# Kernel tuning notes

Measured on AMD Instinct MI355X. Metric: run time of the kernel, lower is better.

## Reference

```python
import math
import jax
import jax.numpy as jnp
from jax import lax

D_MODEL = 1024
BATCH = 1
SEQ = 16384
DEPTH = 4
DEC_BATCH = 32
DEC_SEQ = 64

CHUNK = 64
EPS = 1e-6
N_BRANCH = 3
D_FF = 4 * D_MODEL

A_HEADS = 4
A_DK = 128
A_DV = 128
A_KW = A_HEADS * A_DK
A_VW = A_HEADS * A_DV
A_BLOCK = 32

B_WIDTH = 512
B_BLOCKS = 8
B_BW = B_WIDTH // B_BLOCKS
B_CONV = 4
RG_C = 8.0

C_HEADS = 4
C_DK = 128
C_DV = 128
C_KW = C_HEADS * C_DK
C_VW = C_HEADS * C_DV
C_QKV = 2 * C_KW + C_VW
C_CONV = 4
C_BLOCK = CHUNK

IN_SIZES = (A_KW, A_KW, A_VW, A_VW, B_WIDTH, B_WIDTH, C_QKV, C_VW, C_HEADS, C_HEADS, N_BRANCH * D_MODEL)
D_IN = 2 * A_KW + 2 * A_VW + 2 * B_WIDTH + C_QKV + C_VW + 2 * C_HEADS + N_BRANCH * D_MODEL


def split_points():
    pts, acc = [], 0
    for s in IN_SIZES[:-1]:
        acc += s
        pts.append(acc)
    return pts


def rms_norm(x, w):
    xf = x.astype(jnp.float32)
    y = xf * lax.rsqrt(jnp.mean(xf * xf, axis=-1, keepdims=True) + EPS)
    return (y * w.astype(jnp.float32)).astype(x.dtype)


def l2_norm(x):
    return x * lax.rsqrt(jnp.sum(x * x, axis=-1, keepdims=True) + EPS)


def causal_dwconv(x, prev, w):
    width = w.shape[0]
    t = x.shape[1]
    xp = jnp.concatenate([prev.astype(x.dtype), x], axis=1)
    y = xp[:, 0:t] * w[0]
    for j in range(1, width):
        y = y + xp[:, j:j + t] * w[j]
    return y, xp[:, t:]


def to_blocks(a, block):
    b, t = a.shape[:2]
    n = -(-t // block)
    a = jnp.pad(a, [(0, 0), (0, n * block - t)] + [(0, 0)] * (a.ndim - 2))
    a = a.reshape((b, n, block) + a.shape[2:])
    perm = (1, 0, 3, 2) + tuple(range(4, a.ndim))
    return a.transpose(perm)


def from_blocks(o, t):
    n, b, h, l, d = o.shape
    return o.transpose(1, 0, 3, 2, 4).reshape(b, n * l, h, d)[:, :t]


def hgrn2_core(q, k, v, logf, s0):
    t = q.shape[1]
    qb, kb, vb, gb = (to_blocks(a, A_BLOCK) for a in (q, k, v, logf))
    incl = jnp.tril(jnp.ones((A_BLOCK, A_BLOCK), dtype=bool))

    def step(s, inp):
        q_i, k_i, v_i, g_i = inp
        b = jnp.cumsum(g_i, axis=2)
        diff = b[:, :, :, None, :] - b[:, :, None, :, :]
        decay = jnp.exp(jnp.where(incl[:, :, None], diff, -jnp.inf))
        attn = jnp.einsum('bhtk,bhsk,bhtsk->bhts', q_i, k_i, decay)
        o = jnp.einsum('bhts,bhsv->bhtv', attn, v_i) + jnp.einsum('bhtk,bhkv->bhtv', q_i * jnp.exp(b), s)
        b_last = b[:, :, -1:, :]
        s = jnp.exp(b_last)[:, :, 0, :, None] * s + jnp.einsum('bhsk,bhsv->bhkv', k_i * jnp.exp(b_last - b), v_i)
        return s, o

    s, o = lax.scan(step, s0.astype(jnp.float32), (qb, kb, vb, gb))
    return from_blocks(o, t), s


def gdn_core(q, k, v, g, beta, s0):
    t = q.shape[1]
    qb, kb, vb = (to_blocks(a, C_BLOCK) for a in (q, k, v))
    gb, bb = to_blocks(g, C_BLOCK), to_blocks(beta, C_BLOCK)
    gc = jnp.cumsum(gb, axis=-1)
    incl = jnp.tril(jnp.ones((C_BLOCK, C_BLOCK), dtype=bool))
    strict = jnp.tril(jnp.ones((C_BLOCK, C_BLOCK), dtype=bool), -1)
    decay = jnp.exp(jnp.where(incl, gc[..., :, None] - gc[..., None, :], -jnp.inf))
    k_beta = kb * bb[..., None]
    a_mat = jnp.where(strict, jnp.einsum('nbhtk,nbhsk->nbhts', k_beta, kb) * decay, 0.0)
    eye = jnp.eye(C_BLOCK, dtype=jnp.float32)
    t_mat = lax.linalg.triangular_solve(eye + a_mat, jnp.broadcast_to(eye, a_mat.shape),
                                        left_side=True, lower=True, unit_diagonal=True)
    u = jnp.einsum('nbhts,nbhsv->nbhtv', t_mat, vb * bb[..., None])
    w = jnp.einsum('nbhts,nbhsk->nbhtk', t_mat, k_beta * jnp.exp(gc)[..., None])
    qk = jnp.where(incl, jnp.einsum('nbhtk,nbhsk->nbhts', qb, kb) * decay, 0.0)

    def step(s, inp):
        q_i, k_i, u_i, w_i, g_i, qk_i = inp
        v_new = u_i - jnp.einsum('bhtk,bhkv->bhtv', w_i, s)
        o = (jnp.einsum('bhtk,bhkv->bhtv', q_i * jnp.exp(g_i)[..., None], s)
             + jnp.einsum('bhts,bhsv->bhtv', qk_i, v_new))
        g_last = g_i[..., -1:]
        s = (s * jnp.exp(g_last)[..., None]
             + jnp.einsum('bhtk,bhtv->bhkv', k_i * jnp.exp(g_last - g_i)[..., None], v_new))
        return s, o

    s, o = lax.scan(step, s0.astype(jnp.float32), (qb, kb, u, w, gc, qk))
    return from_blocks(o, t), s


def rg_lru(x, h0, w_a, b_a, w_x, b_x, lam, first):
    f32 = jnp.float32
    b, t, _ = x.shape
    xf = x.astype(f32)
    xb = xf.reshape(b, t, B_BLOCKS, B_BW)
    r = jax.nn.sigmoid(jnp.einsum('btnc,ncd->btnd', xb, w_a.astype(f32)).reshape(b, t, B_WIDTH) + b_a.astype(f32))
    i = jax.nn.sigmoid(jnp.einsum('btnc,ncd->btnd', xb, w_x.astype(f32)).reshape(b, t, B_WIDTH) + b_x.astype(f32))
    log_a = -RG_C * r * jax.nn.softplus(-lam.astype(f32))
    a = jnp.exp(log_a)
    mult = jnp.sqrt(-jnp.expm1(2.0 * log_a))
    if first:
        mult = mult.at[:, 0].set(1.0)
    u = mult * i * xf
    u = u.at[:, 0].add(a[:, 0] * h0.astype(f32))

    def combine(e1, e2):
        return e1[0] * e2[0], e2[0] * e1[1] + e2[1]

    _, h = lax.associative_scan(combine, (a, u), axis=1)
    return h, h[:, -1]


def trunk_layer(x, states, p, lb, first):
    f32 = jnp.float32
    s_a, h_b, conv_b, s_c, conv_c = states
    bsz, t, _ = x.shape
    h = rms_norm(x, p['pre_mix'])
    z = h @ p['w_in']
    (za_q, za_f, za_i, za_g, zb_x, zb_g, zc_qkv, zc_g, zc_beta, zc_alpha, z_merge) = jnp.split(z, split_points(), axis=-1)

    qa = jax.nn.silu(za_q.astype(f32)).reshape(bsz, t, A_HEADS, A_DK)
    zf = za_f.astype(f32)
    lbf = lb.astype(f32)
    logf = jnp.logaddexp(jnp.log(lbf), jnp.log1p(-lbf) + jax.nn.log_sigmoid(zf))
    ka = (1.0 - lbf) * jax.nn.sigmoid(-zf)
    va = za_i.astype(f32).reshape(bsz, t, A_HEADS, A_DV)
    oa, s_a_new = hgrn2_core(qa, ka.reshape(bsz, t, A_HEADS, A_DK), va, logf.reshape(bsz, t, A_HEADS, A_DK), s_a)
    oa = rms_norm(oa, p['a_norm']) * jax.nn.silu(za_g.astype(f32)).reshape(bsz, t, A_HEADS, A_DV)
    oa = oa.reshape(bsz, t, A_VW).astype(x.dtype)

    xb_c, conv_b_new = causal_dwconv(zb_x, conv_b, p['b_conv_w'])
    xb_c = xb_c + p['b_conv_b']
    hb, h_b_new = rg_lru(xb_c, h_b, p['b_gate_a_w'], p['b_gate_a_b'], p['b_gate_x_w'], p['b_gate_x_b'], p['b_lambda'], first)
    ob = (jax.nn.gelu(zb_g.astype(f32)) * hb).astype(x.dtype)

    qkv, conv_c_new = causal_dwconv(zc_qkv, conv_c, p['c_conv_w'])
    qkv = jax.nn.silu(qkv.astype(f32))
    qc, kc, vc = jnp.split(qkv, [C_KW, 2 * C_KW], axis=-1)
    qc = l2_norm(qc.reshape(bsz, t, C_HEADS, C_DK)) * (C_DK ** -0.5)
    kc = l2_norm(kc.reshape(bsz, t, C_HEADS, C_DK))
    vc = vc.reshape(bsz, t, C_HEADS, C_DV)
    beta = jax.nn.sigmoid(zc_beta.astype(f32))
    gdec = -jnp.exp(p['c_a_log'].astype(f32)) * jax.nn.softplus(zc_alpha.astype(f32) + p['c_dt_bias'].astype(f32))
    oc, s_c_new = gdn_core(qc, kc, vc, gdec, beta, s_c)
    oc = rms_norm(oc, p['c_norm']) * jax.nn.silu(zc_g.astype(f32)).reshape(bsz, t, C_HEADS, C_DV)
    oc = oc.reshape(bsz, t, C_VW).astype(x.dtype)

    gates = jax.nn.sigmoid(z_merge.astype(f32)).reshape(bsz, t, N_BRANCH, D_MODEL).astype(x.dtype)
    merged = (gates[:, :, 0] * (oa @ p['w_br_a']) + gates[:, :, 1] * (ob @ p['w_br_b'])
              + gates[:, :, 2] * (oc @ p['w_br_c']))
    x = x + rms_norm(merged @ p['w_out'], p['post_mix'])

    h2 = rms_norm(x, p['pre_mlp'])
    m = jnp.square(jax.nn.relu(h2 @ p['w_up'])) @ p['w_down']
    x = x + rms_norm(m, p['post_mlp'])
    new = (s_a_new, h_b_new, conv_b_new, s_c_new, conv_c_new)
    return x, tuple(n.astype(o.dtype) for n, o in zip(new, states))


def setup_inputs(seed: int = 0) -> dict:
    key = jax.random.key(seed)
    ks = jax.random.split(key, 32)
    f32 = jnp.float32

    def nrm(k, shape, scale):
        return scale * jax.random.normal(k, shape, f32)

    def gain(k, shape):
        return 1.0 + 0.02 * jax.random.normal(k, shape, f32)

    u = jax.random.uniform(ks[20], (DEPTH, B_WIDTH), f32, 0.9, 0.999)
    a_base = u ** (1.0 / RG_C)
    b_lambda = jnp.log(a_base) - jnp.log1p(-a_base)
    c_a_log = jnp.log(jax.random.uniform(ks[22], (DEPTH, C_HEADS), f32, 1.0, 16.0))
    dt = jnp.exp(jax.random.uniform(ks[23], (DEPTH, C_HEADS), f32, math.log(1e-3), math.log(1e-1)))
    c_dt_bias = dt + jnp.log(-jnp.expm1(-dt))
    return {
        'x_prompt': nrm(ks[0], (BATCH, SEQ, D_MODEL), 1.0),
        'x_sample': nrm(ks[1], (DEC_BATCH, DEC_SEQ, D_MODEL), 1.0),
        'state_hgrn': nrm(ks[2], (DEPTH, DEC_BATCH, A_HEADS, A_DK, A_DV), 0.5),
        'state_rglru': nrm(ks[3], (DEPTH, DEC_BATCH, B_WIDTH), 0.5),
        'state_rglru_conv': nrm(ks[4], (DEPTH, DEC_BATCH, B_CONV - 1, B_WIDTH), 1.0),
        'state_gdn': nrm(ks[5], (DEPTH, DEC_BATCH, C_HEADS, C_DK, C_DV), 0.1),
        'state_gdn_conv': nrm(ks[6], (DEPTH, DEC_BATCH, C_CONV - 1, C_QKV), 1.0),
        'lb_raw': nrm(ks[7], (DEPTH, A_KW), 0.1),
        'norm_pre_mix': gain(ks[8], (DEPTH, D_MODEL)),
        'norm_post_mix': gain(ks[9], (DEPTH, D_MODEL)),
        'norm_pre_mlp': gain(ks[10], (DEPTH, D_MODEL)),
        'norm_post_mlp': gain(ks[11], (DEPTH, D_MODEL)),
        'w_in': nrm(ks[12], (DEPTH, D_MODEL, D_IN), D_MODEL ** -0.5),
        'a_norm': gain(ks[13], (DEPTH, A_DV)),
        'b_conv_w': nrm(ks[14], (DEPTH, B_CONV, B_WIDTH), 0.5),
        'b_conv_b': nrm(ks[15], (DEPTH, B_WIDTH), 0.01),
        'b_gate_a_w': nrm(ks[16], (DEPTH, B_BLOCKS, B_BW, B_BW), B_BW ** -0.5),
        'b_gate_a_b': nrm(ks[17], (DEPTH, B_WIDTH), 0.01),
        'b_gate_x_w': nrm(ks[18], (DEPTH, B_BLOCKS, B_BW, B_BW), B_BW ** -0.5),
        'b_gate_x_b': nrm(ks[19], (DEPTH, B_WIDTH), 0.01),
# ... rest of the reference not shown
```

## Files before the change

kernel.hip:

```cpp
#include <hip/hip_runtime.h>
#include <hip/hip_cooperative_groups.h>
#include <cstdio>
namespace cg = cooperative_groups;

#ifndef MULTI_LAUNCH
#define MULTI_LAUNCH 0
#endif

typedef unsigned short u16;
typedef __attribute__((ext_vector_type(8))) short bf16x8;
typedef __attribute__((ext_vector_type(4))) float f32x4;
typedef __attribute__((ext_vector_type(4))) unsigned int u32x4;

constexpr int D = 1024, NTOK = 18432, TP = 16384, NCHUNK = 288, DEPTH = 4, DFF = 4096;
constexpr int DIN = 8200, ZS = 8320;
constexpr int ZA_Q = 0, ZA_F = 512, ZA_I = 1024, ZA_G = 1536, ZB_X = 2048, ZB_G = 2560, ZC_Q = 3072, ZC_V = 4096,
              ZC_G = 4608, ZC_BETA = 5120, ZC_ALPHA = 5124, Z_MERGE = 5128;
constexpr float EPS = 1e-6f;

constexpr size_t O_YP = 0, O_YS = 16777216, O_PH = 18874368, O_PR = 19136512, O_PRC = 19138560, O_PG = 19144704,
                 O_PGC = 19406848, O_SH = 19425280, O_SR = 27813888, O_SRC = 27879424, O_SG = 28076032, O_SGC = 36464640;

constexpr size_t WS_Z = 0;
constexpr size_t WS_WB = WS_Z + (size_t)NTOK * ZS * 2;
// ... 1 lines not shown
                 WB_DN = WB_UP + 4096 * 1024, WB_END = WB_DN + 4096 * 1024;
constexpr size_t WS_G = WS_WB + WB_END * 2;
constexpr size_t G_U = 0, G_W = (size_t)NTOK * 512, G_QP = 2 * G_W, G_KPT = 3 * G_W, G_QK = 4 * G_W, G_END = 4 * G_W + (size_t)NTOK * 256;
constexpr size_t WS_H = WS_G, WS_Y = WS_G + (size_t)NTOK * 1024 * 2;
constexpr size_t WS_HKPT = WS_G + G_END * 2;
constexpr size_t WS_HQK = WS_HKPT + (size_t)NTOK * 512 * 2;
constexpr size_t WS_HDA = WS_HQK + (size_t)NTOK * 256 * 2;
constexpr size_t WS_GGL = WS_HDA + (size_t)NCHUNK * 512 * 4;
constexpr size_t WS_RLA = WS_GGL + 8192;
constexpr size_t WS_RU = WS_RLA + (size_t)NTOK * 512 * 2;
constexpr size_t WS_RAGG = WS_RU + (size_t)NTOK * 512 * 2;
constexpr size_t WS_BAR = WS_RAGG + (size_t)NCHUNK * 512 * 8;
constexpr size_t WS_HS = WS_BAR + 16384;
constexpr size_t WS_HD = WS_HS + (size_t)15 * 4 * 16384 * 4;
constexpr size_t WS_GB = WS_HD + (size_t)15 * 4 * 128 * 4;
constexpr size_t WS_GP = WS_GB + (size_t)15 * 4 * 16384 * 4;
constexpr size_t WS_END = WS_GP + (size_t)15 * 4 * 16384 * 2;

struct Params {
  const float *x_prompt, *x_sample, *st_hgrn, *st_rglru, *st_rglru_conv, *st_gdn, *st_gdn_conv, *lb_raw, *n_pre_mix,
      *n_post_mix, *n_pre_mlp, *n_post_mlp, *w_in, *a_norm, *b_conv_w, *b_conv_b, *b_ga_w, *b_ga_b, *b_gx_w, *b_gx_b,
      *b_lambda, *c_conv_w, *c_a_log, *c_dt_bias, *c_norm, *w_br_a, *w_br_b, *w_br_c, *w_out, *w_up, *w_down;
  float* out;
  char* ws;
};

__device__ __forceinline__ u16 f2bf(float f) {
  unsigned u = __float_as_uint(f);
  u += 0x7fffu + ((u >> 16) & 1u);
  return (u16)(u >> 16);
}
__device__ __forceinline__ float bf2f(u16 h) { return __uint_as_float(((unsigned)h) << 16); }
__device__ __forceinline__ float sigm(float x) { return 1.f / (1.f + __expf(-x)); }
__device__ __forceinline__ float silu(float x) { return x * sigm(x); }
__device__ __forceinline__ float softplus(float x) { return fmaxf(x, 0.f) + __logf(1.f + __expf(-fabsf(x))); }
__device__ __forceinline__ float gelu_t(float x) {
  const float u = 1.5957691216f * (x + 0.044715f * x * x * x);
  return x * sigm(u);
}
__device__ __forceinline__ unsigned pack2(float a, float b) { return (unsigned)f2bf(a) | ((unsigned)f2bf(b) << 16); }

template <class T> __device__ __forceinline__ T* opq(T* x) { asm volatile("" : "+s"(x)); return x; }
#define OPAQUE_TID(t) int t = threadIdx.x; asm volatile("" : "+v"(t))

template <int K>
__device__ __forceinline__ f32x4 mma_lds_(int lane, const u16* a, int lda, const u16* b, int ldb, f32x4 acc) {
  const int r = lane & 15, q = lane >> 4;
  const u16* pa = a + r * lda + q * 8;
  const u16* pb = b + r * ldb + q * 8;
#pragma unroll
  for (int k = 0; k < K; k += 32) {
    bf16x8 af = *(const bf16x8*)(pa + k);
    bf16x8 bf = *(const bf16x8*)(pb + k);
    acc = __builtin_amdgcn_mfma_f32_16x16x32_bf16(af, bf, acc, 0, 0, 0);
  }
  return acc;
}

constexpr int BM = 128, BK = 64, LDT = 72;
constexpr int SMEM_BYTES = 75776;

template <int NJ>
__device__ __forceinline__ void gemm_tile(u16* smem, const u16* __restrict__ A, int lda, const u16* __restrict__ Bt,
                                          int ldb, int K, int m0, int n0, f32x4 (&acc)[4][NJ]) {
  OPAQUE_TID(tid);
  const int lane = tid & 63, wid = tid >> 6, wr = wid >> 1, wc = wid & 1, fr = lane & 15, fq = lane >> 4;
#pragma unroll
  for (int i = 0; i < 4; i++)
#pragma unroll
    for (int j = 0; j < NJ; j++) acc[i][j] = (f32x4){0.f, 0.f, 0.f, 0.f};
  const int lrow = tid >> 3, lc8 = (tid & 7) * 8;
  const u16* ga = A + (size_t)(m0 + lrow) * lda + lc8;
  const u16* gb = Bt + (size_t)(n0 + lrow) * ldb + lc8;
  u32x4 ra[4], rb[NJ];
#pragma unroll
  for (int i = 0; i < 4; i++) {
    ra[i] = *(const u32x4*)(ga + (size_t)i * 32 * lda);
    if (i < NJ) rb[i] = *(const u32x4*)(gb + (size_t)i * 32 * ldb);
  }
#pragma unroll
  for (int i = 0; i < 4; i++) {
    *(u32x4*)(smem + (lrow + i * 32) * LDT + lc8) = ra[i];
    if (i < NJ) *(u32x4*)(smem + BM * LDT + (lrow + i * 32) * LDT + lc8) = rb[i];
  }
  __syncthreads();
  const int nk = K / BK;
  for (int kt = 0; kt < nk; kt++) {
    const int cur = kt & 1;
    const bool more = (kt + 1 < nk);
    if (more) {
      ga += BK; gb += BK;
#pragma unroll
      for (int i = 0; i < 4; i++) {
        ra[i] = *(const u32x4*)(ga + (size_t)i * 32 * lda);
        if (i < NJ) rb[i] = *(const u32x4*)(gb + (size_t)i * 32 * ldb);
      }
    }
    const u16* a = smem + cur * 2 * BM * LDT + (wr * 64 + fr) * LDT + fq * 8;
    const u16* b = smem + cur * 2 * BM * LDT + BM * LDT + (wc * 16 * NJ + fr) * LDT + fq * 8;
#pragma unroll
    for (int ks = 0; ks < 2; ks++) {
      bf16x8 af[4], bf[NJ];
#pragma unroll
      for (int i = 0; i < 4; i++) {
        af[i] = *(const bf16x8*)(a + i * 16 * LDT + ks * 32);
        if (i < NJ) bf[i] = *(const bf16x8*)(b + i * 16 * LDT + ks * 32);
      }
#pragma unroll
      for (int i = 0; i < 4; i++)
#pragma unroll
        for (int j = 0; j < NJ; j++) acc[i][j] = __builtin_amdgcn_mfma_f32_16x16x32_bf16(af[i], bf[j], acc[i][j], 0, 0, 0);
    }
    if (more) {
      u16* sa = smem + (cur ^ 1) * 2 * BM * LDT;
#pragma unroll
      for (int i = 0; i < 4; i++) {
        *(u32x4*)(sa + (lrow + i * 32) * LDT + lc8) = ra[i];
        if (i < NJ) *(u32x4*)(sa + BM * LDT + (lrow + i * 32) * LDT + lc8) = rb[i];
      }
    }
    __syncthreads();
  }
}

__device__ __forceinline__ void tile_coords(int tile, int NT, int& mt, int& nt) {
  const int band = tile / (8 * NT), within = tile % (8 * NT);
  mt = band * 8 + (within & 7);
  nt = within >> 3;
}

__device__ __forceinline__ void gemm_phase(u16* smem, const u16* A, int lda, const u16* Bt, int ldb, int N, int K, u16* C, int ldc, int EPI) {
  const int NT = N / 128, MT = NTOK / 128;
  OPAQUE_TID(tid);
  const int lane = tid & 63, wid = tid >> 6, wr = wid >> 1, wc = wid & 1, fr = lane & 15, fq = lane >> 4;
  for (int tile = blockIdx.x; tile < MT * NT; tile += gridDim.x) {
    int mt, nt;
    tile_coords(tile, NT, mt, nt);
    f32x4 acc[4][4];
    gemm_tile<4>(smem, A, lda, Bt, ldb, K, mt * 128, nt * 128, acc);
#pragma unroll
    for (int i = 0; i < 4; i++)
#pragma unroll
      for (int j = 0; j < 4; j++)
#pragma unroll
        for (int e = 0; e < 4; e++) {
          const int row = mt * 128 + wr * 64 + i * 16 + fq * 4 + e, col = nt * 128 + wc * 64 + j * 16 + fr;
          float v = acc[i][j][e];
          if (EPI == 1) { v = fmaxf(v, 0.f); v = v * v; }
          C[(size_t)row * ldc + col] = f2bf(v);
        }
  }
}

constexpr int BMB = 288, LDB_ = 40, STG = (BMB + 128) * LDB_;
__device__ __forceinline__ void gemm_big_phase(u16* smem, const u16* __restrict__ A, int lda, const u16* __restrict__ Bt, int ldb,
                                               int N, int K, u16* C, int ldc, int EPI) {
  const int NT = N / 128, MT = NTOK / BMB;
  OPAQUE_TID(tid);
  const int lane = tid & 63, wid = tid >> 6, wr = wid >> 1, wc = wid & 1, fr = lane & 15, fq = lane >> 4;
  const int lrow = tid >> 2, lc8 = (tid & 3) * 8;
  const int nmc = (NT + 7) >> 3;
  const bool xcd_order = (gridDim.x == 512);
  const int nwork = xcd_order ? 8 * nmc * 64 : MT * NT;
  for (int w = blockIdx.x; w < nwork; w += gridDim.x) {
    int mt, nt;
    if (xcd_order) {
      const int q = (w >> 9) * 8 + (w & 7), slot = (w >> 3) & 63;
      mt = (q & 7) * 8 + (slot & 7); nt = (q >> 3) * 8 + (slot >> 3);
      if (nt >= NT) continue;
    } else {
      tile_coords(w, NT, mt, nt);
    }
    const int m0 = mt * BMB, n0 = nt * 128;
    f32x4 acc[9][4];
#pragma unroll
    for (int i = 0; i < 9; i++)
#pragma unroll
      for (int j = 0; j < 4; j++) acc[i][j] = (f32x4){0.f, 0.f, 0.f, 0.f};
    const u16* ga = A + (size_t)(m0 + lrow) * lda + lc8;
    const u16* gb = Bt + (size_t)(n0 + lrow) * ldb + lc8;
    u32x4 ra[5], rb[2];
#pragma unroll
    for (int i = 0; i < 4; i++) ra[i] = *(const u32x4*)(ga + (size_t)i * 64 * lda);
    if (tid < 128) ra[4] = *(const u32x4*)(ga + (size_t)256 * lda);
#pragma unroll
    for (int i = 0; i < 2; i++) rb[i] = *(const u32x4*)(gb + (size_t)i * 64 * ldb);
#pragma unroll
    for (int i = 0; i < 4; i++) *(u32x4*)(smem + (lrow + i * 64) * LDB_ + lc8) = ra[i];
    if (tid < 128) *(u32x4*)(smem + (lrow + 256) * LDB_ + lc8) = ra[4];
#pragma unroll
    for (int i = 0; i < 2; i++) *(u32x4*)(smem + (BMB + lrow + i * 64) * LDB_ + lc8) = rb[i];
    __syncthreads();
    const int nk = K / 32;
    for (int kt = 0; kt < nk; kt++) {
      const int cur = kt & 1;
      const bool more = (kt + 1 < nk);
      if (more) {
        ga += 32; gb += 32;
#pragma unroll
        for (int i = 0; i < 4; i++) ra[i] = *(const u32x4*)(ga + (size_t)i * 64 * lda);
        if (tid < 128) ra[4] = *(const u32x4*)(ga + (size_t)256 * lda);
#pragma unroll
        for (int i = 0; i < 2; i++) rb[i] = *(const u32x4*)(gb + (size_t)i * 64 * ldb);
      }
      const u16* a = smem + cur * STG + (wr * 144 + fr) * LDB_ + fq * 8;
      const u16* b = smem + cur * STG + (BMB + wc * 64 + fr) * LDB_ + fq * 8;
      bf16x8 bf[4];
#pragma unroll
      for (int j = 0; j < 4; j++) bf[j] = *(const bf16x8*)(b + j * 16 * LDB_);
#pragma unroll
      for (int i = 0; i < 9; i++) {
        const bf16x8 af = *(const bf16x8*)(a + i * 16 * LDB_);
#pragma unroll
        for (int j = 0; j < 4; j++) acc[i][j] = __builtin_amdgcn_mfma_f32_16x16x32_bf16(af, bf[j], acc[i][j], 0, 0, 0);
      }
      if (more) {
        u16* sa = smem + (cur ^ 1) * STG;
#pragma unroll
        for (int i = 0; i < 4; i++) *(u32x4*)(sa + (lrow + i * 64) * LDB_ + lc8) = ra[i];
        if (tid < 128) *(u32x4*)(sa + (lrow + 256) * LDB_ + lc8) = ra[4];
#pragma unroll
        for (int i = 0; i < 2; i++) *(u32x4*)(sa + (BMB + lrow + i * 64) * LDB_ + lc8) = rb[i];
      }
      __syncthreads();
    }
    {
      u16* scr = smem + STG + wid * 16 * 72;
#pragma unroll
      for (int i = 0; i < 9; i++) {
#pragma unroll
        for (int j = 0; j < 4; j++)
#pragma unroll
          for (int e = 0; e < 4; e++) {
            float v = acc[i][j][e];
            if (EPI == 1) { v = fmaxf(v, 0.f); v = v * v; }
            scr[(fq * 4 + e) * 72 + j * 16 + fr] = f2bf(v);
          }
#pragma unroll
        for (int h = 0; h < 2; h++) {
          const int rr = h * 8 + (lane >> 3), cc = (lane & 7) * 8;
          const u32x4 v = *(const u32x4*)(scr + rr * 72 + cc);
          *(u32x4*)(C + (size_t)(m0 + wr * 144 + i * 16 + rr) * ldc + n0 + wc * 64 + cc) = v;
        }
      }
    }
  }
}

__device__ __forceinline__ void merge_phase(u16* smem, const Params& p) {
  const u16* z = (const u16*)(p.ws + WS_Z);
  const u16* wb = (const u16*)(p.ws + WS_WB) + WB_BR;
  const u16* ru = (const u16*)(p.ws + WS_RU);
  u16* H = (u16*)(p.ws + WS_H);
  const int NT = 8, MT = NTOK / 128;
  OPAQUE_TID(tid);
  const int lane = tid & 63, wid = tid >> 6, wr = wid >> 1, wc = wid & 1, fr = lane & 15, fq = lane >> 4;
  const int lrow = tid >> 3, lc8 = (tid & 7) * 8;
  for (int tile = blockIdx.x; tile < MT * NT; tile += gridDim.x) {
    int mt, nt;
    tile_coords(tile, NT, mt, nt);
    const int m0 = mt * 128, n0 = nt * 128;
    f32x4 tot[4][4], acc[4][4];
#pragma unroll
    for (int i = 0; i < 4; i++)
#pragma unroll
      for (int j = 0; j < 4; j++) { tot[i][j] = (f32x4){0.f, 0.f, 0.f, 0.f}; acc[i][j] = tot[i][j]; }
    u32x4 ra[4], rb[4];
    unsigned gv[4][4][2];
#define MG_LOAD(it_) do { \
      const int sg_ = (it_) >> 3, kk_ = (it_) & 7; \
      const u16* A_ = (sg_ == 0) ? z + ZA_I : (sg_ == 1) ? ru : z + ZC_V; \
      const int lda_ = (sg_ == 1) ? 512 : ZS; \
      const u16* ga_ = A_ + (size_t)(m0 + lrow) * lda_ + kk_ * 64 + lc8; \
      const u16* gb_ = wb + (size_t)sg_ * 1024 * 512 + (size_t)(n0 + lrow) * 512 + kk_ * 64 + lc8; \
      _Pragma("unroll") \
      for (int i = 0; i < 4; i++) ra[i] = *(const u32x4*)(ga_ + (size_t)i * 32 * lda_); \
      _Pragma("unroll") \
      for (int i = 0; i < 4; i++) rb[i] = *(const u32x4*)(gb_ + (size_t)i * 32 * 512); \
    } while (0)
#define MG_STORE(st_) do { \
      u16* sa_ = smem + (st_) * 2 * BM * LDT; \
      _Pragma("unroll") \
      for (int i = 0; i < 4; i++) *(u32x4*)(sa_ + (lrow + i * 32) * LDT + lc8) = ra[i]; \
      _Pragma("unroll") \
      for (int i = 0; i < 4; i++) *(u32x4*)(sa_ + BM * LDT + (lrow + i * 32) * LDT + lc8) = rb[i]; \
    } while (0)
    MG_LOAD(0);
    MG_STORE(0);
    __syncthreads();
    for (int it = 0; it < 24; it++) {
      const int cur = it & 1, sg = it >> 3, kk = it & 7;
      if (kk == 0) {
#pragma unroll
        for (int i = 0; i < 4; i++)
#pragma unroll
          for (int j = 0; j < 4; j++) {
            const u16* gp = z + (size_t)(m0 + wr * 64 + i * 16 + fq * 4) * ZS + Z_MERGE + sg * 1024 + n0 + wc * 64 + j * 16 + fr;
            gv[i][j][0] = (unsigned)gp[0] | ((unsigned)gp[ZS] << 16);
            gv[i][j][1] = (unsigned)gp[2 * ZS] | ((unsigned)gp[3 * ZS] << 16);
          }
      }
      if (it + 1 < 24) MG_LOAD(it + 1);
      const u16* a = smem + cur * 2 * BM * LDT + (wr * 64 + fr) * LDT + fq * 8;
      const u16* b = smem + cur * 2 * BM * LDT + BM * LDT + (wc * 64 + fr) * LDT + fq * 8;
#pragma unroll
      for (int ks = 0; ks < 2; ks++) {
        bf16x8 af[4], bf[4];
#pragma unroll
        for (int i = 0; i < 4; i++) af[i] = *(const bf16x8*)(a + i * 16 * LDT + ks * 32);
#pragma unroll
        for (int j = 0; j < 4; j++) bf[j] = *(const bf16x8*)(b + j * 16 * LDT + ks * 32);
#pragma unroll
        for (int i = 0; i < 4; i++)
#pragma unroll
          for (int j = 0; j < 4; j++) acc[i][j] = __builtin_amdgcn_mfma_f32_16x16x32_bf16(af[i], bf[j], acc[i][j], 0, 0, 0);
      }
      if (it + 1 < 24) MG_STORE(cur ^ 1);
      if (kk == 7) {
#pragma unroll
        for (int i = 0; i < 4; i++)
#pragma unroll
          for (int j = 0; j < 4; j++) {
            tot[i][j][0] += sigm(bf2f((u16)(gv[i][j][0] & 0xffff))) * acc[i][j][0];
            tot[i][j][1] += sigm(bf2f((u16)(gv[i][j][0] >> 16))) * acc[i][j][1];
            tot[i][j][2] += sigm(bf2f((u16)(gv[i][j][1] & 0xffff))) * acc[i][j][2];
            tot[i][j][3] += sigm(bf2f((u16)(gv[i][j][1] >> 16))) * acc[i][j][3];
            acc[i][j] = (f32x4){0.f, 0.f, 0.f, 0.f};
          }
      }
      __syncthreads();
    }
#pragma unroll
    for (int i = 0; i < 4; i++)
#pragma unroll
      for (int j = 0; j < 4; j++)
#pragma unroll
        for (int e = 0; e < 4; e++) {
          const int row = m0 + wr * 64 + i * 16 + fq * 4 + e, col = n0 + wc * 64 + j * 16 + fr;
          H[(size_t)row * 1024 + col] = f2bf(tot[i][j][e]);
        }
  }
}

__device__ __forceinline__ void merge_big_phase(u16* smem, const Params& p) {
  const u16* z = (const u16*)(p.ws + WS_Z);
  const u16* wb = (const u16*)(p.ws + WS_WB) + WB_BR;
  const u16* ru = (const u16*)(p.ws + WS_RU);
  u16* H = (u16*)(p.ws + WS_H);
  const int NT = 8, MT = NTOK / BMB;
  OPAQUE_TID(tid);
  const int lane = tid & 63, wid = tid >> 6, wr = wid >> 1, wc = wid & 1, fr = lane & 15, fq = lane >> 4;
  const int lrow = tid >> 2, lc8 = (tid & 3) * 8;
  for (int tile = blockIdx.x; tile < MT * NT; tile += gridDim.x) {
    int mt, nt;
    tile_coords(tile, NT, mt, nt);
    const int m0 = mt * BMB, n0 = nt * 128;
    f32x4 acc[9][4];
#pragma unroll
    for (int i = 0; i < 9; i++)
#pragma unroll
      for (int j = 0; j < 4; j++) acc[i][j] = (f32x4){0.f, 0.f, 0.f, 0.f};
    u32x4 ra[5], rb[2];
#define MB_LOAD() do { \
      _Pragma("unroll") \
      for (int i = 0; i < 4; i++) ra[i] = *(const u32x4*)(ga + (size_t)i * 64 * lda); \
      if (tid < 128) ra[4] = *(const u32x4*)(ga + (size_t)256 * lda); \
      _Pragma("unroll") \
      for (int i = 0; i < 2; i++) rb[i] = *(const u32x4*)(gb + (size_t)i * 64 * 512); \
    } while (0)
#define MB_STORE(stg_) do { \
      u16* sa_ = smem + (stg_) * STG; \
      _Pragma("unroll") \
      for (int i = 0; i < 4; i++) *(u32x4*)(sa_ + (lrow + i * 64) * LDB_ + lc8) = ra[i]; \
      if (tid < 128) *(u32x4*)(sa_ + (lrow + 256) * LDB_ + lc8) = ra[4]; \
      _Pragma("unroll") \
      for (int i = 0; i < 2; i++) *(u32x4*)(sa_ + (BMB + lrow + i * 64) * LDB_ + lc8) = rb[i]; \
    } while (0)
#define MB_GSTRIP_LOAD(G_, i_) do { \
        int t_ = tid; asm volatile("" : "+v"(t_)); \
        const int ln_ = t_ & 63, wd_ = t_ >> 6; \
// ... 330 lines not shown
      const int colq = part * 512 + hd * 128 + c8;
      u32x4 v = (u32x4){0u, 0u, 0u, 0u};
      if (idx < 67 * 16) {
        if (rr >= 0 || !first) {
          v = *(const u32x4*)(z + (size_t)(tok0 + rr) * ZS + ZC_Q + colq);
        } else if (c >= 256) {
          const float* st = p.st_gdn_conv + ((size_t)(l * 32 + sb) * 3 + row) * 1536 + colq;
          const float4 f0 = *(const float4*)st, f1 = *(const float4*)(st + 4);
          v = (u32x4){pack2(f0.x, f0.y), pack2(f0.z, f0.w), pack2(f1.x, f1.y), pack2(f1.z, f1.w)};
        }
      }
      rraw[part][i] = v;
    }
#pragma unroll
  for (int part = 0; part < 3; part++) {
    if (part > 0) __syncthreads();
#pragma unroll
    for (int i = 0; i < 5; i++) {
      const int idx = tid + i * 256, row = idx >> 4, c8 = (idx & 15) * 8;
      if (idx < 67 * 16) *(u32x4*)(sraw + row * 136 + c8) = rraw[part][i];
    }
    __syncthreads();
    {
      const int cc = tid & 127, half = tid >> 7, colq = part * 512 + hd * 128 + cc;
      const float* cw = p.c_conv_w + (size_t)l * 4 * 1536 + colq;
      const float w0 = cw[0], w1 = cw[1536], w2 = cw[2 * 1536], w3 = cw[3 * 1536];
      const u16* src = sraw + (half * 32) * 136 + cc;
      u16* dst = smem + part * 64 * 136 + (half * 32) * 136 + cc;
      float x0 = bf2f(src[0]), x1 = bf2f(src[136]), x2 = bf2f(src[2 * 136]);
#pragma unroll 8
      for (int t = 0; t < 32; t++) {
        const float x3 = bf2f(src[(t + 3) * 136]);
        const float y = w0 * x0 + w1 * x1 + w2 * x2 + w3 * x3;
        dst[t * 136] = f2bf(silu(y));
        x0 = x1; x1 = x2; x2 = x3;
      }
      if ((c == 255 || c >= 256) && half == 0) {
        float* dsto = (c == 255) ? p.out + O_PGC + (size_t)l * 3 * 1536 : p.out + O_SGC + (size_t)(l * 32 + sb) * 3 * 1536;
#pragma unroll
        for (int j = 0; j < 3; j++) dsto[j * 1536 + colq] = bf2f(sraw[(64 + j) * 136 + cc]);
      }
    }
  }
  __syncthreads();
  {
    const int t = tid >> 2, qd = tid & 3;
#pragma unroll
    for (int part = 0; part < 2; part++) {
      u16* r = smem + part * 64 * 136 + t * 136 + qd * 32;
      float ss = 0.f;
#pragma unroll
      for (int i = 0; i < 32; i++) { const float v = bf2f(r[i]); ss += v * v; }
      ss += __shfl_xor(ss, 1);
      ss += __shfl_xor(ss, 2);
      const float sc = rsqrtf(ss + EPS) * (part == 0 ? 0.08838834764831845f : 1.f);
#pragma unroll
      for (int i = 0; i < 32; i++) r[i] = f2bf(bf2f(r[i]) * sc);
    }
  }
  if (tid < 64) {
    const float beta = sigm(bf2f(z[(size_t)(tok0 + tid) * ZS + ZC_BETA + hd]));
    const float al = bf2f(z[(size_t)(tok0 + tid) * ZS + ZC_ALPHA + hd]);
    float g = -__expf(p.c_a_log[l * 4 + hd]) * softplus(al + p.c_dt_bias[l * 4 + hd]);
#pragma unroll
    for (int o = 1; o < 64; o <<= 1) {
      const float v = __shfl_up(g, o);
      if (lane >= o) g += v;
    }
    sgc[tid] = g;
    sbeta[tid] = beta;
  }
  __syncthreads();
  {
    u16* gqk = (u16*)(p.ws + WS_G) + G_QK;
    const int ti = wid;
    for (int si = 0; si < 4; si++) {
      f32x4 a1 = (f32x4){0.f, 0.f, 0.f, 0.f}, a2 = (f32x4){0.f, 0.f, 0.f, 0.f};
      if (si <= ti) {
        a1 = mma_lds_<128>(lane, sk + ti * 16 * 136, 136, sk + si * 16 * 136, 136, a1);
        a2 = mma_lds_<128>(lane, sq + ti * 16 * 136, 136, sk + si * 16 * 136, 136, a2);
      }
#pragma unroll
      for (int e = 0; e < 4; e++) {
        const int t = ti * 16 + fq * 4 + e, s = si * 16 + fr;
        const float dec = (s <= t) ? __expf(sgc[t] - sgc[s]) : 0.f;
        sAm[s * 68 + t] = (s < t) ? sbeta[t] * a1[e] * dec : 0.f;
        gqk[(size_t)(tok0 + t) * 256 + hd * 64 + s] = f2bf((s <= t) ? a2[e] * dec : 0.f);
      }
    }
  }
  __syncthreads();
  {
    const int col = tid & 127, isw = tid >> 7;
    const u16* src = isw ? sk : sv;
    u16* dst = (u16*)(p.ws + WS_G) + (isw ? G_W : G_U) + (size_t)tok0 * 512 + hd * 128 + col;
    float r[64];
#pragma unroll
    for (int t = 0; t < 64; t++) {
      float a = bf2f(src[t * 136 + col]) * sbeta[t];
      if (isw) a *= __expf(sgc[t]);
      r[t] = a;
    }
#pragma unroll
    for (int j = 0; j < 64; j++) {
      const float xj = r[j];
      *dst = f2bf(xj);
      dst += 512;
#pragma unroll
      for (int g = (j + 1) / 4; g < 16; g++) {
        const float4 a4 = *(const float4*)(sAm + j * 68 + g * 4);
        if (g * 4 > j) r[g * 4] -= a4.x * xj;
        if (g * 4 + 1 > j) r[g * 4 + 1] -= a4.y * xj;
        if (g * 4 + 2 > j) r[g * 4 + 2] -= a4.z * xj;
        if (g * 4 + 3 > j) r[g * 4 + 3] -= a4.w * xj;
      }
    }
  }
  {
    u16* gqp = (u16*)(p.ws + WS_G) + G_QP;
    const float gl = sgc[63];
#pragma unroll 4
    for (int i = 0; i < 32; i++) {
      const int e = tid + i * 256, t = e >> 7, cc = e & 127;
      gqp[(size_t)(tok0 + t) * 512 + hd * 128 + cc] = f2bf(bf2f(sq[t * 136 + cc]) * __expf(sgc[t]));
    }
    u16* kpt = (u16*)(p.ws + WS_G) + G_KPT + (size_t)(c * 4 + hd) * 128 * 64;
#pragma unroll 4
    for (int i = 0; i < 32; i++) {
      const int e = tid + i * 256, dk = e >> 6, t = e & 63;
      kpt[dk * 64 + t] = f2bf(bf2f(sk[t * 136 + dk]) * __expf(gl - sgc[t]));
    }
    if (tid == 0) ((float*)(p.ws + WS_GGL))[c * 4 + hd] = __expf(gl);
  }
  __syncthreads();
}

__device__ __forceinline__ void rglru_prep(u16* smem, const Params& p, int l, int c, int n) {
  const u16* z = (const u16*)(p.ws + WS_Z);
  float* sx = (float*)smem;
  float* su = sx + 64 * 65;
  u16* sxb = (u16*)(su + 64 * 65);
  u16* swa = sxb + 64 * 72;
  u16* swx = swa + 64 * 72;
  OPAQUE_TID(tid);
  const int lane = tid & 63, wid = tid >> 6, fr = lane & 15, fq = lane >> 4;
  const int tok0 = c * 64;
  const bool first = (c == 0) || (c >= 256);
  const int sb = c - 256;
  {
    const int ch = tid & 63, tq = tid >> 6, col = n * 64 + ch;
    const float* cw = p.b_conv_w + (size_t)l * 4 * 512 + col;
    const float w0 = cw[0], w1 = cw[512], w2 = cw[1024], w3 = cw[1536], bias = p.b_conv_b[l * 512 + col];
    u16* sraw = swx + 64 * 72;
    float gwa[16], gwx[16];
    {
      const float* wa = p.b_ga_w + ((size_t)l * 8 + n) * 4096;
      const float* wx = p.b_gx_w + ((size_t)l * 8 + n) * 4096;
#pragma unroll
      for (int i = 0; i < 16; i++) { gwa[i] = wa[tid + i * 256]; gwx[i] = wx[tid + i * 256]; }
    }
    {
      u32x4 rr4[3];
#pragma unroll
      for (int i = 0; i < 3; i++) {
        const int idx = tid + i * 256, row = idx >> 3, c8 = (idx & 7) * 8, rr = row - 3;
        u32x4 v = (u32x4){0u, 0u, 0u, 0u};
        if (idx < 67 * 8) {
          if (rr >= 0 || !first) {
            v = *(const u32x4*)(z + (size_t)(tok0 + rr) * ZS + ZB_X + n * 64 + c8);
          } else if (c >= 256) {
            const float* st = p.st_rglru_conv + ((size_t)(l * 32 + sb) * 3 + row) * 512 + n * 64 + c8;
            const float4 f0 = *(const float4*)st, f1 = *(const float4*)(st + 4);
            v = (u32x4){pack2(f0.x, f0.y), pack2(f0.z, f0.w), pack2(f1.x, f1.y), pack2(f1.z, f1.w)};
          }
        }
        rr4[i] = v;
      }
#pragma unroll
      for (int i = 0; i < 3; i++) {
        const int idx = tid + i * 256, row = idx >> 3, c8 = (idx & 7) * 8;
        if (idx < 67 * 8) *(u32x4*)(sraw + row * 72 + c8) = rr4[i];
      }
    }
    __syncthreads();
    {
      const u16* src = sraw + (tq * 16) * 72 + ch;
      float x0 = bf2f(src[0]), x1 = bf2f(src[72]), x2 = bf2f(src[2 * 72]);
#pragma unroll 8
      for (int i = 0; i < 16; i++) {
        const int t = tq * 16 + i;
        const float x3 = bf2f(src[(i + 3) * 72]);
        const float y = w0 * x0 + w1 * x1 + w2 * x2 + w3 * x3 + bias;
        sx[t * 65 + ch] = y;
        sxb[t * 72 + ch] = f2bf(y);
        x0 = x1; x1 = x2; x2 = x3;
      }
    }
#pragma unroll
    for (int i = 0; i < 16; i++) {
      const int e = tid + i * 256, cin = e >> 6, d = e & 63;
      swa[d * 72 + cin] = f2bf(gwa[i]);
      swx[d * 72 + cin] = f2bf(gwx[i]);
    }
    if (c == 255 || c >= 256) {
      float* dst = (c == 255) ? p.out + O_PRC + (size_t)l * 3 * 512 : p.out + O_SRC + (size_t)(l * 32 + sb) * 3 * 512;
      if (tid < 192) {
        const int j = tid >> 6;
        dst[j * 512 + col] = bf2f(sraw[(64 + j) * 72 + ch]);
      }
    }
  }
  __syncthreads();
  f32x4 ra[4], rx[4];
  {
    const int ti = wid;
#pragma unroll
    for (int si = 0; si < 4; si++) {
      ra[si] = mma_lds_<64>(lane, sxb + ti * 16 * 72, 72, swa + si * 16 * 72, 72, (f32x4){0.f, 0.f, 0.f, 0.f});
      rx[si] = mma_lds_<64>(lane, sxb + ti * 16 * 72, 72, swx + si * 16 * 72, 72, (f32x4){0.f, 0.f, 0.f, 0.f});
    }
  }
  float lav[4][4], uv[4][4];
  {
    const int ti = wid;
#pragma unroll
    for (int si = 0; si < 4; si++) {
      const int d = si * 16 + fr, col = n * 64 + d;
      const float ba = p.b_ga_b[l * 512 + col], bx = p.b_gx_b[l * 512 + col];
      const float sp = softplus(-p.b_lambda[l * 512 + col]);
#pragma unroll
      for (int e = 0; e < 4; e++) {
        const int t = ti * 16 + fq * 4 + e;
        const float r = sigm(ra[si][e] + ba), ig = sigm(rx[si][e] + bx);
        const float la = -8.f * r * sp;
        float mult = sqrtf(fmaxf(1.f - __expf(2.f * la), 0.f));
        if (c == 0 && t == 0) mult = 1.f;
        const float u = mult * ig * sx[t * 65 + d];
        lav[si][e] = bf2f(f2bf(la));
        uv[si][e] = bf2f(f2bf(u));
      }
    }
  }
  __syncthreads();
  {
    const int ti = wid;
    u16* rla = (u16*)(p.ws + WS_RLA);
    u16* ru = (u16*)(p.ws + WS_RU);
#pragma unroll
    for (int si = 0; si < 4; si++) {
      const int d = si * 16 + fr, col = n * 64 + d;
#pragma unroll
      for (int e = 0; e < 4; e++) {
        const int t = ti * 16 + fq * 4 + e;
        sx[t * 65 + d] = lav[si][e];
        su[t * 65 + d] = uv[si][e];
        rla[(size_t)(tok0 + t) * 512 + col] = f2bf(lav[si][e]);
        ru[(size_t)(tok0 + t) * 512 + col] = f2bf(uv[si][e]);
      }
    }
  }
  __syncthreads();
  if (tid < 64) {
    float h = 0.f, sl = 0.f;
    for (int t = 0; t < 64; t++) {
      const float la = sx[t * 65 + tid];
      h = __expf(la) * h + su[t * 65 + tid];
      sl += la;
    }
    float* agg = (float*)(p.ws + WS_RAGG) + ((size_t)c * 512 + n * 64 + tid) * 2;
    agg[0] = sl;
    agg[1] = h;
  }
  __syncthreads();
}

__device__ __forceinline__ void rglru_scan(const Params& p, int l, int c, int hf) {
  OPAQUE_TID(tid);
  const int col = hf * 256 + tid;
  const int tok0 = c * 64;
  float h = 0.f;
  if (c >= 256) {
    h = p.st_rglru[(size_t)(l * 32 + (c - 256)) * 512 + col];
  } else {
    const float* agg = (const float*)(p.ws + WS_RAGG) + (size_t)col * 2;
    for (int cc = 0; cc < c; cc += 16) {
      float2 ab[16];
#pragma unroll
      for (int i = 0; i < 16; i++) ab[i] = *(const float2*)(agg + (size_t)min(cc + i, c - 1) * 1024);
#pragma unroll
      for (int i = 0; i < 16; i++) if (cc + i < c) h = __expf(ab[i].x) * h + ab[i].y;
    }
  }
  const u16* rla = (const u16*)(p.ws + WS_RLA) + (size_t)tok0 * 512 + col;
  u16* ru = (u16*)(p.ws + WS_RU) + (size_t)tok0 * 512 + col;
  for (int t0 = 0; t0 < 64; t0 += 32) {
    float la[32], u[32];
#pragma unroll
    for (int i = 0; i < 32; i++) { la[i] = bf2f(rla[(size_t)(t0 + i) * 512]); u[i] = bf2f(ru[(size_t)(t0 + i) * 512]); }
#pragma unroll
    for (int i = 0; i < 32; i++) {
      h = __expf(la[i]) * h + u[i];
      ru[(size_t)(t0 + i) * 512] = f2bf(h);
    }
  }
  if (c == 255) p.out[O_PR + (size_t)l * 512 + col] = h;
  else if (c >= 256) p.out[O_SR + (size_t)(l * 32 + (c - 256)) * 512 + col] = h;
}

template <bool GDN>
__device__ __forceinline__ void mat_scan(u16* smem, const Params& p, int l, int kind, int seg, int seq, int hd, int sl) {
  u16* z = (u16*)(p.ws + WS_Z);
  u16* sW = smem;
  u16* sQP = smem + 64 * 136;
  u16* sKT = smem + 2 * 64 * 136;
  u16* sQK = sKT + 128 * 72;
  u16* sSt = sQK + 64 * 72;
  u16* sVt = sSt + 32 * 136;
  OPAQUE_TID(tid);
  const int lane = tid & 63, wid = tid >> 6, fr = lane & 15, fq = lane >> 4;
  const int nchunk = (kind == 0) ? 1 : 16;
  const int c0 = (kind == 0) ? 255 + seq : seg * 16;
  const int cg = sl & 3;
  const int dvc = cg * 32 + fr;
  const bool full = (kind != 1);
  const bool uzero = (kind == 1 && sl >= 4);
  const int r16 = tid >> 4, c16 = (tid & 15) * 8;
  const int r8 = tid >> 3, c8 = (tid & 7) * 8;
  f32x4 S[2][2];
  f32x4 Dacc[2];
  { float one_ = 1.f; asm volatile("" : "+v"(one_)); Dacc[0] = (f32x4){one_, one_, one_, one_}; Dacc[1] = Dacc[0]; }
  if (kind == 0) {
    const float* st = (GDN ? p.st_gdn : p.st_hgrn) + ((size_t)(l * 32 + (seq - 1)) * 4 + hd) * 16384;
#pragma unroll
    for (int i = 0; i < 2; i++)
#pragma unroll
      for (int n = 0; n < 2; n++)
#pragma unroll
        for (int e = 0; e < 4; e++) S[i][n][e] = st[((wid * 2 + i) * 16 + fq * 4 + e) * 128 + dvc + n * 16];
  } else if (kind == 1) {
#pragma unroll
    for (int i = 0; i < 2; i++)
#pragma unroll
      for (int n = 0; n < 2; n++)
#pragma unroll
        for (int e = 0; e < 4; e++)
          S[i][n][e] = (sl >= 4 && ((wid * 2 + i) * 16 + fq * 4 + e) == (sl - 4) * 32 + n * 16 + fr) ? 1.f : 0.f;
  } else {
#pragma unroll
    for (int i = 0; i < 2; i++)
#pragma unroll
      for (int n = 0; n < 2; n++) S[i][n] = (f32x4){0.f, 0.f, 0.f, 0.f};
    if (!GDN) {
      const float* hs = (const float*)(p.ws + WS_HS);
      const float* hdp = (const float*)(p.ws + WS_HD);
#pragma unroll 4
// ... 500 lines not shown
```

Measured before the change: 6.927 ms.

## Use direct global-to-LDS loads with XOR swizzle in big GEMM phase

Replaces the register-staged global->LDS copy in the large GEMM with global_load_lds_dwordx4 (inline asm setting M0), writing unpadded 32-wide rows with an XOR swizzle to avoid bank conflicts. The next stage is issued before the MFMA loop and waited on with vmcnt(0) before the barrier. This frees VGPRs and the LDS store instructions, at the cost of relying on hand-written asm and a full vmcnt wait each k-step. It also moves the RG-LRU gate-weight loads later so they are no longer held in registers across the conv section.

```diff
diff --git a/kernel.hip b/kernel.hip
--- a/kernel.hip
+++ b/kernel.hip
@@ -177,13 +177,19 @@
   }
 }
 
+__device__ __forceinline__ void glds16(const void* gsrc, unsigned lds_dst) {
+  unsigned keep;
+  asm volatile("s_mov_b32 %0, m0\n\ts_mov_b32 m0, %2\n\ts_nop 0\n\tglobal_load_lds_dwordx4 %1, off\n\ts_mov_b32 m0, %0"
+               : "=&s"(keep) : "v"(gsrc), "s"(lds_dst) : "memory");
+}
+
 constexpr int BMB = 288, LDB_ = 40, STG = (BMB + 128) * LDB_;
+constexpr int STGG = (BMB + 128) * 32;
 __device__ __forceinline__ void gemm_big_phase(u16* smem, const u16* __restrict__ A, int lda, const u16* __restrict__ Bt, int ldb,
                                                int N, int K, u16* C, int ldc, int EPI) {
   const int NT = N / 128, MT = NTOK / BMB;
   OPAQUE_TID(tid);
   const int lane = tid & 63, wid = tid >> 6, wr = wid >> 1, wc = wid & 1, fr = lane & 15, fq = lane >> 4;
-  const int lrow = tid >> 2, lc8 = (tid & 3) * 8;
   const int nmc = (NT + 7) >> 3;
   const bool xcd_order = (gridDim.x == 512);
   const int nwork = xcd_order ? 8 * nmc * 64 : MT * NT;
@@ -202,55 +208,49 @@
     for (int i = 0; i < 9; i++)
 #pragma unroll
       for (int j = 0; j < 4; j++) acc[i][j] = (f32x4){0.f, 0.f, 0.f, 0.f};
-    const u16* ga = A + (size_t)(m0 + lrow) * lda + lc8;
-    const u16* gb = Bt + (size_t)(n0 + lrow) * ldb + lc8;
-    u32x4 ra[5], rb[2];
-#pragma unroll
-    for (int i = 0; i < 4; i++) ra[i] = *(const u32x4*)(ga + (size_t)i * 64 * lda);
-    if (tid < 128) ra[4] = *(const u32x4*)(ga + (size_t)256 * lda);
-#pragma unroll
-    for (int i = 0; i < 2; i++) rb[i] = *(const u32x4*)(gb + (size_t)i * 64 * ldb);
-#pragma unroll
-    for (int i = 0; i < 4; i++) *(u32x4*)(smem + (lrow + i * 64) * LDB_ + lc8) = ra[i];
-    if (tid < 128) *(u32x4*)(smem + (lrow + 256) * LDB_ + lc8) = ra[4];
-#pragma unroll
-    for (int i = 0; i < 2; i++) *(u32x4*)(smem + (BMB + lrow + i * 64) * LDB_ + lc8) = rb[i];
+    const int gl_row = lane >> 2, gl_c = (lane & 3) ^ ((lane >> 4) & 3);
+    const unsigned oA = ((unsigned)(m0 + gl_row) * (unsigned)lda + gl_c * 8) * 2u;
+    const unsigned oB = ((unsigned)(n0 + gl_row) * (unsigned)ldb + gl_c * 8) * 2u;
+    const char* Ab = (const char*)A; const char* Bb = (const char*)Bt;
+    const int pc = fq ^ (fr >> 2);
+    const int nk = K / 32;
+    const int uw = __builtin_amdgcn_readfirstlane(wid);
+    const unsigned lds0 = (unsigned)__builtin_amdgcn_readfirstlane((int)(unsigned)(size_t)smem);
+#define GG_STAGE(st_, kt_) do { \
+      _Pragma("unroll") \
+      for (int k_ = 0; k_ < 5; k_++) { \
+        const int a_ = uw + 4 * k_; \
+        if (a_ < 18) glds16(Ab + (oA + (unsigned)((16 * a_) * lda + (kt_) * 32) * 2u), lds0 + (unsigned)(((st_) * STGG + a_ * 512) * 2)); \
+      } \
+      _Pragma("unroll") \
+      for (int k_ = 0; k_ < 2; k_++) { \
+        const int b_ = uw + 4 * k_; \
+        glds16(Bb + (oB + (unsigned)((16 * b_) * ldb + (kt_) * 32) * 2u), lds0 + (unsigned)(((st_) * STGG + 9216 + b_ * 512) * 2)); \
+      } \
+    } while (0)
+    GG_STAGE(0, 0);
+    asm volatile("s_waitcnt vmcnt(0)" ::: "memory");
     __syncthreads();
-    const int nk = K / 32;
     for (int kt = 0; kt < nk; kt++) {
       const int cur = kt & 1;
-      const bool more = (kt + 1 < nk);
-      if (more) {
-        ga += 32; gb += 32;
-#pragma unroll
-        for (int i = 0; i < 4; i++) ra[i] = *(const u32x4*)(ga + (size_t)i * 64 * lda);
-        if (tid < 128) ra[4] = *(const u32x4*)(ga + (size_t)256 * lda);
-#pragma unroll
-        for (int i = 0; i < 2; i++) rb[i] = *(const u32x4*)(gb + (size_t)i * 64 * ldb);
-      }
-      const u16* a = smem + cur * STG + (wr * 144 + fr) * LDB_ + fq * 8;
-      const u16* b = smem + cur * STG + (BMB + wc * 64 + fr) * LDB_ + fq * 8;
+      if (kt + 1 < nk) GG_STAGE(cur ^ 1, kt + 1);
+      const u16* a = smem + cur * STGG + (wr * 144 + fr) * 32 + pc * 8;
+      const u16* b = smem + cur * STGG + 9216 + (wc * 64 + fr) * 32 + pc * 8;
       bf16x8 bf[4];
 #pragma unroll
-      for (int j = 0; j < 4; j++) bf[j] = *(const bf16x8*)(b + j * 16 * LDB_);
+      for (int j = 0; j < 4; j++) bf[j] = *(const bf16x8*)(b + j * 512);
 #pragma unroll
       for (int i = 0; i < 9; i++) {
-        const bf16x8 af = *(const bf16x8*)(a + i * 16 * LDB_);
+        const bf16x8 af = *(const bf16x8*)(a + i * 512);
 #pragma unroll
         for (int j = 0; j < 4; j++) acc[i][j] = __builtin_amdgcn_mfma_f32_16x16x32_bf16(af, bf[j], acc[i][j], 0, 0, 0);
       }
-      if (more) {
-        u16* sa = smem + (cur ^ 1) * STG;
-#pragma unroll
-        for (int i = 0; i < 4; i++) *(u32x4*)(sa + (lrow + i * 64) * LDB_ + lc8) = ra[i];
-        if (tid < 128) *(u32x4*)(sa + (lrow + 256) * LDB_ + lc8) = ra[4];
-#pragma unroll
-        for (int i = 0; i < 2; i++) *(u32x4*)(sa + (BMB + lrow + i * 64) * LDB_ + lc8) = rb[i];
-      }
+      __builtin_amdgcn_sched_barrier(0);
+      asm volatile("s_waitcnt vmcnt(0)" ::: "memory");
       __syncthreads();
     }
     {
-      u16* scr = smem + STG + wid * 16 * 72;
+      u16* scr = smem + STGG + wid * 16 * 72;
 #pragma unroll
       for (int i = 0; i < 9; i++) {
 #pragma unroll
@@ -887,13 +887,6 @@
     const float* cw = p.b_conv_w + (size_t)l * 4 * 512 + col;
     const float w0 = cw[0], w1 = cw[512], w2 = cw[1024], w3 = cw[1536], bias = p.b_conv_b[l * 512 + col];
     u16* sraw = swx + 64 * 72;
-    float gwa[16], gwx[16];
-    {
-      const float* wa = p.b_ga_w + ((size_t)l * 8 + n) * 4096;
-      const float* wx = p.b_gx_w + ((size_t)l * 8 + n) * 4096;
-#pragma unroll
-      for (int i = 0; i < 16; i++) { gwa[i] = wa[tid + i * 256]; gwx[i] = wx[tid + i * 256]; }
-    }
     {
       u32x4 rr4[3];
 #pragma unroll
@@ -931,11 +924,13 @@
         x0 = x1; x1 = x2; x2 = x3;
       }
     }
+    const float* wa = p.b_ga_w + ((size_t)l * 8 + n) * 4096;
+    const float* wx = p.b_gx_w + ((size_t)l * 8 + n) * 4096;
 #pragma unroll
     for (int i = 0; i < 16; i++) {
       const int e = tid + i * 256, cin = e >> 6, d = e & 63;
-      swa[d * 72 + cin] = f2bf(gwa[i]);
-      swx[d * 72 + cin] = f2bf(gwx[i]);
+      swa[d * 72 + cin] = f2bf(wa[e]);
+      swx[d * 72 + cin] = f2bf(wx[e]);
     }
     if (c == 255 || c >= 256) {
       float* dst = (c == 255) ? p.out + O_PRC + (size_t)l * 3 * 512 : p.out + O_SRC + (size_t)(l * 32 + sb) * 3 * 512;
```

After: 6.706 ms. 1.03x faster.
